# Kernel optimization log

Hardware: AMD Instinct MI355X
Metric: run time of the kernel (lower is better)

## Reference

```python
"""Hybrid bidirectional encoder layer (Hymba-style parallel head groups) applied to two request groups with shared weights.

Each layer:
  mod = silu(c) @ w_ada + b_ada -> (shift1, scale1, gate1, shift2, scale2, gate2)
  h   = RMSNorm(x) * (1 + scale1) + shift1
  p   = h @ w_in                               single combined projection, columns split among head groups
  A   = dilated sliding-window attention (LongNet mixture of dilations (128,1),(512,4),(2048,16), ALiBi, QK-norm),
        the three dilation patterns merged per position with weights proportional to their softmax denominators
  R   = bidirectional RWKV-7 time mixing (forward + backward scan, separate decay / in-context-rate parameters)
  x   = x + gate1 * (concat[A * beta, R] @ w_out)
  h   = RMSNorm(x) * (1 + scale2) + shift2
  x   = x + gate2 * (relu(h @ w_ff1)^2 @ w_ff2)

Inputs : x_prompt (BATCH, SEQ, D_MODEL), x_sample (DEC_BATCH, DEC_SEQ, D_MODEL),
         c_prompt (BATCH, D_MODEL), c_sample (DEC_BATCH, D_MODEL), weights with leading DEPTH axis.
Outputs: (y_prompt (BATCH, SEQ, D_MODEL), y_sample (DEC_BATCH, DEC_SEQ, D_MODEL)).
"""
import jax, jax.numpy as jnp
from jax import lax
import numpy as np

D_MODEL = 1024
BATCH = 1
SEQ = 16384
DEPTH = 1
DEC_BATCH = 32
DEC_SEQ = 2048

HEAD_DIM = 64
ATTN_WIDTH = D_MODEL // 2
ATTN_HEADS = ATTN_WIDTH // HEAD_DIM
RWKV_WIDTH = D_MODEL - ATTN_WIDTH
RWKV_HEADS = RWKV_WIDTH // HEAD_DIM
DECAY_RANK = 64
ICLR_RANK = 64
GATE_RANK = 128
D_FF = 4 * D_MODEL
DILATION_PATTERNS = ((128, 1), (512, 4), (2048, 16))
ATTN_IN = 3 * ATTN_WIDTH
RWKV_IN = 3 * RWKV_WIDTH + 2 * DECAY_RANK + 2 * ICLR_RANK + GATE_RANK
IN_WIDTH = ATTN_IN + RWKV_IN
NORM_EPS = 1e-6
LN_X_EPS = 64e-5
NEG_INF = -1e30


def rmsnorm(x, g):
    x32 = x.astype(jnp.float32)
    y = x32 * lax.rsqrt(jnp.mean(x32 * x32, axis=-1, keepdims=True) + NORM_EPS) * g
    return y.astype(x.dtype)


def alibi_slopes(n_heads):
    return 2.0 ** (-8.0 * (jnp.arange(n_heads, dtype=jnp.float32) + 1.0) / n_heads)


def dilated_band_attention(q, k, v, dil, half, slopes):
    '''q,k,v: (B,S,H,Dh). Each query t attends to t + j*dil for j in [-half, half].
    Positions are regrouped by residue mod dil (stride gather), then a banded attention with
    blocks of `half` queries against 3 neighbouring key blocks is run on each residue sequence.
    Returns normalised output (B,S,H,Dh) f32 and log-sum-exp (B,S,H) f32.'''
    B, S, H, Dh = q.shape
    L = S // dil
    nb = -(-L // half)
    Lp = nb * half
    N = B * dil

    def to_sub(z):
        return z.reshape(B, L, dil, H, Dh).transpose(0, 2, 1, 3, 4).reshape(N, L, H, Dh)

    def band(z):
        zp = jnp.pad(z, ((0, 0), (half, Lp - L + half), (0, 0), (0, 0))).reshape(N, nb + 2, half, H, Dh)
        return jnp.concatenate([zp[:, :-2], zp[:, 1:-1], zp[:, 2:]], axis=2)

    qb = jnp.pad(to_sub(q), ((0, 0), (0, Lp - L), (0, 0), (0, 0))).reshape(N, nb, half, H, Dh)
    kb = band(to_sub(k))
    vb = band(to_sub(v))

    qi = jnp.arange(half)[:, None]
    kj = jnp.arange(3 * half)[None, :]
    rel = kj - half - qi
    kpos = jnp.arange(nb)[:, None, None] * half + kj[None] - half
    valid = (jnp.abs(rel)[None] <= half) & (kpos >= 0) & (kpos < L)
    bias = -(slopes[:, None, None] * (dil * jnp.abs(rel)).astype(jnp.float32))

    s = jnp.einsum('nbqhd,nbkhd->nbhqk', qb, kb).astype(jnp.float32) + bias[None, None]
    s = jnp.where(valid[None, :, None], s, NEG_INF)
    m = jnp.max(s, axis=-1, keepdims=True)
    p = jnp.exp(s - m)
    l = jnp.sum(p, axis=-1)
    o = jnp.einsum('nbhqk,nbkhd->nbqhd', p.astype(vb.dtype), vb).astype(jnp.float32)
    o = o / jnp.swapaxes(l, 2, 3)[..., None]
    lse = jnp.swapaxes(m[..., 0] + jnp.log(l), 2, 3)

    def from_sub(z):
        tail = z.shape[3:]
        z = z.reshape(B, dil, Lp, *tail)[:, :, :L]
        return jnp.swapaxes(z, 1, 2).reshape(B, S, *tail)

    return from_sub(o), from_sub(lse)


def head_rmsnorm(z, g):
    z32 = z.astype(jnp.float32)
    return (z32 * lax.rsqrt(jnp.mean(z32 * z32, axis=-1, keepdims=True) + NORM_EPS) * g).astype(z.dtype)


def attention_mixer(p, q_norm_g, k_norm_g, attn_beta):
    B, S, _ = p.shape
    q, k, v = (z.reshape(B, S, ATTN_HEADS, HEAD_DIM) for z in jnp.split(p, 3, axis=-1))
    q = head_rmsnorm(q, q_norm_g) * (HEAD_DIM ** -0.5)
    k = head_rmsnorm(k, k_norm_g)
    slopes = alibi_slopes(ATTN_HEADS)
    outs, lses = [], []
    for window, dil in DILATION_PATTERNS:
        o, lse = dilated_band_attention(q, k, v, dil, window // (2 * dil), slopes)
        outs.append(o)
        lses.append(lse)
    wts = jax.nn.softmax(jnp.stack(lses), axis=0)
    o = jnp.sum(wts[..., None] * jnp.stack(outs), axis=0)
    return (o.reshape(B, S, ATTN_WIDTH) * attn_beta).astype(p.dtype)


def _rwkv_step(state, inp):
    w, kk, b, k, v, r = inp
    sa = jnp.einsum('dbhvk,dbhk->dbhv', state, kk)
    state = state * w[..., None, :] - sa[..., :, None] * b[..., None, :] + v[..., :, None] * k[..., None, :]
    y = jnp.einsum('dbhvk,dbhk->dbhv', state, r)
    return state, y


def rwkv7_mixer(p, mu_prev, mu_next, w0, w_up, a0, a_up, g_up, k_k, k_a, r_k, ln_x_w, ln_x_b):
    B, S, _ = p.shape
    f32 = jnp.float32
    prev = jnp.pad(p[:, :-1], ((0, 0), (1, 0), (0, 0)))
    nxt = jnp.pad(p[:, 1:], ((0, 0), (0, 1), (0, 0)))
    p = p + mu_prev * (prev - p) + mu_next * (nxt - p)
    cuts = tuple(int(c) for c in np.cumsum([RWKV_WIDTH] * 3 + [DECAY_RANK] * 2 + [ICLR_RANK] * 2))
    r, k, v, wd_f, wd_b, ad_f, ad_b, gd = jnp.split(p, cuts, axis=-1)
    wd = jnp.stack([wd_f, wd_b])
    ad = jnp.stack([ad_f, ad_b])
    w_raw = (w0[:, None, None] + jnp.einsum('dbsr,drc->dbsc', jnp.tanh(wd), w_up)).astype(f32)
    decay = jnp.exp(-jnp.exp(-jax.nn.softplus(-w_raw) - 0.5))
    a = jax.nn.sigmoid((a0[:, None, None] + jnp.einsum('dbsr,drc->dbsc', ad, a_up)).astype(f32))
    g = jax.nn.sigmoid(gd) @ g_up

    def heads(z):
        return z.reshape(*z.shape[:-1], RWKV_HEADS, HEAD_DIM)

    r32, k32, v32 = r.astype(f32), k.astype(f32), v.astype(f32)
    kk = heads(k32 * k_k)
    kk = kk * lax.rsqrt(jnp.maximum(jnp.sum(kk * kk, axis=-1, keepdims=True), 1e-24))
    kd = heads(k32[None] * (1.0 + (a - 1.0) * k_a))
    bd = kk[None] * heads(a)
    rh, vh = heads(r32), heads(v32)

    def both(z):
        return jnp.stack([z, jnp.flip(z, 1)])

    def dirs(z):
        return jnp.stack([z[0], jnp.flip(z[1], 1)])

    seqs = (dirs(heads(decay)), both(kk), dirs(bd), dirs(kd), both(vh), both(rh))
    seqs = tuple(jnp.moveaxis(z, 2, 0) for z in seqs)
    state0 = jnp.zeros((2, B, RWKV_HEADS, HEAD_DIM, HEAD_DIM), f32)
    _, ys = lax.scan(_rwkv_step, state0, seqs)
    ys = jnp.moveaxis(ys, 0, 2)
    y = ys[0] + jnp.flip(ys[1], 1)
    mu = jnp.mean(y, axis=-1, keepdims=True)
    var = jnp.mean(jnp.square(y - mu), axis=-1, keepdims=True)
    yn = ((y - mu) * lax.rsqrt(var + LN_X_EPS)).reshape(B, S, RWKV_WIDTH) * ln_x_w + ln_x_b
    bonus = jnp.sum(rh * (kd[0] + kd[1]) * r_k, axis=-1, keepdims=True) * vh
    out = (yn + bonus.reshape(B, S, RWKV_WIDTH)) * g
    return out.astype(p.dtype)


def encoder_layer(x, c, w_ada, b_ada, g_norm1, g_norm2, w_in, q_norm_g, k_norm_g, attn_beta,
                  mu_prev, mu_next, w0, w_up, a0, a_up, g_up, k_k, k_a, r_k, ln_x_w, ln_x_b,
                  w_out, w_ff1, w_ff2):
    mod = jax.nn.silu(c) @ w_ada + b_ada
    sh1, sc1, gt1, sh2, sc2, gt2 = (m[:, None, :] for m in jnp.split(mod, 6, axis=-1))
    h = rmsnorm(x, g_norm1) * (1.0 + sc1) + sh1
    p = h @ w_in
    attn = attention_mixer(p[..., :ATTN_IN], q_norm_g, k_norm_g, attn_beta)
    rw = rwkv7_mixer(p[..., ATTN_IN:], mu_prev, mu_next, w0, w_up, a0, a_up, g_up,
                     k_k, k_a, r_k, ln_x_w, ln_x_b)
    x = x + gt1 * (jnp.concatenate([attn, rw], axis=-1) @ w_out)
    h = rmsnorm(x, g_norm2) * (1.0 + sc2) + sh2
    x = x + gt2 * (jnp.square(jax.nn.relu(h @ w_ff1)) @ w_ff2)
    return x


def setup_inputs(seed: int = 0) -> dict:
    key = jax.random.key(seed)
    ks = jax.random.split(key, 32)
    f32 = jnp.float32
    L = DEPTH

    def nrm(k, shape, scale):
        return jax.random.normal(k, shape, f32) * scale

    return {
        'x_prompt': nrm(ks[0], (BATCH, SEQ, D_MODEL), 1.0),
        'x_sample': nrm(ks[1], (DEC_BATCH, DEC_SEQ, D_MODEL), 1.0),
        'c_prompt': nrm(ks[2], (BATCH, D_MODEL), 1.0),
        'c_sample': nrm(ks[3], (DEC_BATCH, D_MODEL), 1.0),
        'w_ada': nrm(ks[4], (L, D_MODEL, 6 * D_MODEL), 0.5 * D_MODEL ** -0.5),
        'b_ada': nrm(ks[5], (L, 6 * D_MODEL), 0.02),
        'g_norm1': 1.0 + nrm(ks[6], (L, D_MODEL), 0.02),
        'g_norm2': 1.0 + nrm(ks[7], (L, D_MODEL), 0.02),
        'w_in': nrm(ks[8], (L, D_MODEL, IN_WIDTH), D_MODEL ** -0.5),
        'q_norm_g': 1.0 + nrm(ks[9], (L, HEAD_DIM), 0.02),
        'k_norm_g': 1.0 + nrm(ks[10], (L, HEAD_DIM), 0.02),
        'attn_beta': 1.0 + nrm(ks[11], (L, ATTN_WIDTH), 0.02),
        'mu_prev': jax.random.uniform(ks[12], (L, RWKV_IN), f32, 0.0, 0.5),
        'mu_next': jax.random.uniform(ks[13], (L, RWKV_IN), f32, 0.0, 0.5),
        'w0': jax.random.uniform(ks[14], (L, 2, RWKV_WIDTH), f32, -5.0, 0.0),
        'w_up': nrm(ks[15], (L, 2, DECAY_RANK, RWKV_WIDTH), 0.1),
        'a0': nrm(ks[16], (L, 2, RWKV_WIDTH), 0.5),
        'a_up': nrm(ks[17], (L, 2, ICLR_RANK, RWKV_WIDTH), 0.1),
        'g_up': nrm(ks[18], (L, GATE_RANK, RWKV_WIDTH), GATE_RANK ** -0.5),
        'k_k': 0.85 + nrm(ks[19], (L, RWKV_WIDTH), 0.05),
        'k_a': 1.0 + nrm(ks[20], (L, RWKV_WIDTH), 0.05),
        'r_k': nrm(ks[21], (L, RWKV_HEADS, HEAD_DIM), 0.1),
        'ln_x_w': 1.0 + nrm(ks[22], (L, RWKV_WIDTH), 0.02),
        'ln_x_b': nrm(ks[23], (L, RWKV_WIDTH), 0.02),
        'w_out': nrm(ks[24], (L, D_MODEL, D_MODEL), D_MODEL ** -0.5),
        'w_ff1': nrm(ks[25], (L, D_MODEL, D_FF), D_MODEL ** -0.5),
        'w_ff2': nrm(ks[26], (L, D_FF, D_MODEL), 0.5 * D_FF ** -0.5),
    }


def reference(x_prompt, x_sample, c_prompt, c_sample, w_ada, b_ada, g_norm1, g_norm2, w_in,
              q_norm_g, k_norm_g, attn_beta, mu_prev, mu_next, w0, w_up, a0, a_up, g_up,
              k_k, k_a, r_k, ln_x_w, ln_x_b, w_out, w_ff1, w_ff2):
    y_prompt = x_prompt
    y_sample = x_sample
    for i in range(DEPTH):
        layer_params = (w_ada[i], b_ada[i], g_norm1[i], g_norm2[i], w_in[i], q_norm_g[i], k_norm_g[i],
                        attn_beta[i], mu_prev[i], mu_next[i], w0[i], w_up[i], a0[i], a_up[i], g_up[i],
                        k_k[i], k_a[i], r_k[i], ln_x_w[i], ln_x_b[i], w_out[i], w_ff1[i], w_ff2[i])
        y_prompt = encoder_layer(y_prompt, c_prompt, *layer_params)
        y_sample = encoder_layer(y_sample, c_sample, *layer_params)
    return (y_prompt, y_sample)
```

## Files before the change

kernel.hip:

```cpp
#include <hip/hip_runtime.h>
#include <hip/hip_cooperative_groups.h>
#include <cstdio>
namespace cg = cooperative_groups;

#define LAS __attribute__((address_space(3)))
typedef unsigned short bf16_t;
typedef short bf16x8 __attribute__((ext_vector_type(8)));
typedef float f32x4 __attribute__((ext_vector_type(4)));
typedef float f32x2 __attribute__((ext_vector_type(2)));
typedef unsigned u32x4 __attribute__((ext_vector_type(4)));
typedef unsigned u32x2 __attribute__((ext_vector_type(2)));

constexpr int NTOK = 81920, NP = 16384, SS = 2048, DM = 1024, NSEQ = 33;
constexpr int NIN = 3456, NINP = 3584, DFF = 4096;
constexpr float NORM_EPS = 1e-6f, LNX_EPS = 64e-5f;
constexpr int LDS_BYTES = 131072 + 16;
constexpr int NPH = 12;

constexpr size_t OFF_WIN = 0;
constexpr size_t OFF_WOUT = OFF_WIN + (size_t)NINP * 1024 * 2;
constexpr size_t OFF_WFF1 = OFF_WOUT + (size_t)1024 * 1024 * 2;
constexpr size_t OFF_WFF2 = OFF_WFF1 + (size_t)4096 * 1024 * 2;
constexpr size_t OFF_WL = OFF_WFF2 + (size_t)1024 * 4096 * 2;
constexpr size_t OFF_MOD = OFF_WL + (size_t)2560 * 384 * 2;
constexpr size_t OFF_C = OFF_MOD + (size_t)NSEQ * 6144 * 4;
constexpr size_t OFF_H = OFF_C + (size_t)2 * NTOK * 8 * 4;
constexpr size_t OFF_PR = OFF_H + (size_t)NTOK * 1024 * 2;
constexpr size_t OFF_LORA = OFF_PR + (size_t)NTOK * 1920 * 2;
constexpr size_t OFF_Y = OFF_LORA + (size_t)NTOK * 2048 * 2;
constexpr size_t OFF_SUM = OFF_Y + (size_t)NTOK * 1024 * 2;
constexpr size_t OFF_FLAG = OFF_SUM + (size_t)16 * 64 * 32768;
constexpr size_t OFF_BAR = OFF_FLAG + 256;
constexpr size_t BAR_BYTES = 3456 * 4;
constexpr int XCD_BAR_WORDS_C = 3456;
constexpr size_t WS_END = OFF_BAR + 16384;
constexpr size_t OFF_X5 = OFF_Y;
constexpr size_t OFF_HID = OFF_PR;
static_assert(OFF_HID + (size_t)NTOK * 4096 * 2 <= WS_END, "hid fits");
constexpr size_t OUT_OFF_G = (size_t)NTOK * 1536 * 2;

struct Args {
    const float* in[27];
    float* out;
    unsigned char* ws;
    int ph_lo, ph_hi;
};
enum { I_XP = 0, I_XS, I_CP, I_CS, I_WADA, I_BADA, I_G1, I_G2, I_WIN, I_QG, I_KG, I_BETA, I_MUP, I_MUN, I_W0, I_WUP, I_A0, I_AUP, I_GUP, I_KK, I_KA, I_RK, I_LNW, I_LNB, I_WOUT, I_WFF1, I_WFF2 };

__device__ __forceinline__ float bf2f(bf16_t b) { return __uint_as_float(((unsigned)b) << 16); }
__device__ __forceinline__ bf16_t f2bf(float f) { unsigned u = __float_as_uint(f); u += 0x7FFFu + ((u >> 16) & 1u); return (bf16_t)(u >> 16); }
__device__ __forceinline__ unsigned cvt_pk_bf16(float lo, float hi) { unsigned r; asm volatile("v_cvt_pk_bf16_f32 %0, %1, %2" : "=v"(r) : "v"(lo), "v"(hi)); return r; }
__device__ __forceinline__ float lo_bf(unsigned u) { return __uint_as_float(u << 16); }
__device__ __forceinline__ float hi_bf(unsigned u) { return __uint_as_float(u & 0xffff0000u); }
template <int CTRL> __device__ __forceinline__ float dpp_mov(float x) { return __int_as_float(__builtin_amdgcn_update_dpp(0, __float_as_int(x), CTRL, 0xF, 0xF, true)); }
__device__ __forceinline__ float wave_sum(float v) {
    v += dpp_mov<0xB1>(v); v += dpp_mov<0x4E>(v); v += dpp_mov<0x141>(v); v += dpp_mov<0x140>(v);
    const float s0 = __int_as_float(__builtin_amdgcn_readlane(__float_as_int(v), 0)), s1 = __int_as_float(__builtin_amdgcn_readlane(__float_as_int(v), 16));
    const float s2 = __int_as_float(__builtin_amdgcn_readlane(__float_as_int(v), 32)), s3 = __int_as_float(__builtin_amdgcn_readlane(__float_as_int(v), 48));
    return (s0 + s1) + (s2 + s3);
}
__device__ __forceinline__ float wave_max(float v) {
#pragma unroll
    for (int o = 32; o >= 1; o >>= 1) v = fmaxf(v, __shfl_xor(v, o));
    return v;
}
__device__ __forceinline__ int seq_of_row(int row) { return row < NP ? 0 : 1 + (row - NP) / SS; }

namespace pg8 {
constexpr int BM = 256, BK = 64, HALF = 128, HTB = HALF * BK * 2, STAGE_BYTES = 8 * HTB, NXCD = 8, WGM = 8;
__device__ __forceinline__ int lds_byte(int r, int c) { const int st = (r >> 4) * 2 + (c >> 5), rr = r & 15, cc = c & 31, ob = rr * 64 + cc * 2; return st * 1024 + (ob ^ (((ob >> 9) & 1) << 5)); }
__device__ __forceinline__ void stage_rc(int b, int& R, int& C) { const int st = b / 1024, sb = b % 1024, swz = sb ^ (((sb >> 9) & 1) << 5); R = (st >> 1) * 16 + swz / 64; C = (st & 1) * 32 + (swz % 64) / 2; }
__device__ __forceinline__ int perm32(int rho) { const int n = rho >> 4, i = rho & 15; return 8 * (i >> 2) + 4 * n + (i & 3); }
struct Unit { int pm, pn; };
struct Gemm { const bf16_t* A; const bf16_t* Bt; int M, N, K; };
struct StaticOrder {
    int nM, nN, nwg, G, c;
    __device__ void init(int M, int N, int G_, int c_) { nM = M / BM; nN = N / BM; nwg = nM * nN; G = G_; c = c_; }
    __device__ bool next(int i, Unit& u) const {
        const long L = (long)i * G + c; if (L >= nwg) return false;
        int wgid = (int)L; { const int q = nwg / NXCD, r = nwg % NXCD, xcd = wgid % NXCD, off = wgid / NXCD; wgid = (xcd < r ? xcd * (q + 1) : r * (q + 1) + (xcd - r) * q) + off; }
        const int nig = WGM * nN, gid = wgid / nig, fm = gid * WGM, gsz = (nM - fm) < WGM ? (nM - fm) : WGM;
        u.pm = fm + ((wgid % nig) % gsz); u.pn = (wgid % nig) / gsz; return true;
    }
};

template <class Epi>
__device__ __forceinline__ void gemm_phase(LAS unsigned char* lds, const Gemm g, const StaticOrder& S, const Epi& E) {
// ... 174 lines not shown
                for (int bj = 0; bj < 2; ++bj) { f32x4 v0 = acc[ai][bj][m][0], v1 = acc[ai][bj][m][1];
#pragma unroll
                    for (int j = 0; j < 4; ++j) { const float a = fmaxf(v0[j], 0.f), b = fmaxf(v1[j], 0.f); v0[j] = a * a; v1[j] = b * b; }
                    u32x4 w; w.x = cvt_pk_bf16(v0[0], v0[1]); w.y = cvt_pk_bf16(v0[2], v0[3]); w.z = cvt_pk_bf16(v1[0], v1[1]); w.w = cvt_pk_bf16(v1[2], v1[3]);
                    *(u32x4*)(rowp + bj * 128) = w; } }
    }
};
struct EpiRes {
    static constexpr bool PERM = false, HEADMAP = false;
    float* out; const float* xp; const float* xs; const float* mod; int gate_off;
    __device__ __forceinline__ void operator()(const AccT& acc, const Unit& u, int wr, int wc, int fr, int fq) const {
        const int row0 = u.pm * 256 + wr * 64 + fr, col0 = u.pn * 256 + wc * 32 + 4 * fq;
        const int sq = seq_of_row(u.pm * 256);
        const float* gp = mod + (size_t)sq * 6144 + gate_off + col0;
        f32x4 gv[2][2];
#pragma unroll
        for (int bj = 0; bj < 2; ++bj)
#pragma unroll
            for (int n = 0; n < 2; ++n) gv[bj][n] = *(const f32x4*)(gp + bj * 128 + n * 16);
#pragma unroll
        for (int ai = 0; ai < 2; ++ai)
#pragma unroll
            for (int m = 0; m < 4; ++m) { const int row = row0 + ai * 128 + m * 16;
                float* op = out + (size_t)row * DM + col0;
                const float* rp = xp ? (row < NP ? xp + (size_t)row * DM : xs + (size_t)(row - NP) * DM) + col0 : op;
#pragma unroll
                for (int bj = 0; bj < 2; ++bj)
#pragma unroll
                    for (int n = 0; n < 2; ++n) { const f32x4 r = *(const f32x4*)(rp + bj * 128 + n * 16);
                        *(f32x4*)(op + bj * 128 + n * 16) = r + gv[bj][n] * acc[ai][bj][m][n]; } }
    }
};

__device__ void xpose_tile(LAS float* tile, const float* W, int N, int K, int k0, int n0, bf16_t* Wt) {
    const int tid = threadIdx.x;
#pragma unroll
    for (int i = 0; i < 8; ++i) { const int kk = (tid >> 6) + 8 * i, nn = tid & 63; tile[kk * 65 + nn] = W[(size_t)(k0 + kk) * N + n0 + nn]; }
    __syncthreads();
#pragma unroll
    for (int i = 0; i < 8; ++i) { const int nn = (tid >> 6) + 8 * i, kk = tid & 63; Wt[(size_t)(n0 + nn) * K + k0 + kk] = f2bf(tile[kk * 65 + nn]); }
    __syncthreads();
}
__device__ void phase_prep_weights(const Args& a, LAS unsigned char* lds) {
    LAS float* tile = (LAS float*)lds;
    bf16_t* WIN = (bf16_t*)(a.ws + OFF_WIN); bf16_t* WOUT = (bf16_t*)(a.ws + OFF_WOUT); bf16_t* WFF1 = (bf16_t*)(a.ws + OFF_WFF1); bf16_t* WFF2 = (bf16_t*)(a.ws + OFF_WFF2); bf16_t* WL = (bf16_t*)(a.ws + OFF_WL);
    for (int t = blockIdx.x; t < 3168; t += gridDim.x) {
        if (t < 864) { const int kt = t / 54, ntl = t % 54; xpose_tile(tile, a.in[I_WIN], NIN, 1024, kt * 64, ntl * 64, WIN); }
        else if (t < 1120) { const int u = t - 864; xpose_tile(tile, a.in[I_WOUT], 1024, 1024, (u / 16) * 64, (u % 16) * 64, WOUT); }
        else if (t < 2144) { const int u = t - 1120; xpose_tile(tile, a.in[I_WFF1], 4096, 1024, (u / 64) * 64, (u % 64) * 64, WFF1); }
        else { const int u = t - 2144; xpose_tile(tile, a.in[I_WFF2], 1024, 4096, (u / 16) * 64, (u % 16) * 64, WFF2); }
    }
    const int gtid = blockIdx.x * 512 + threadIdx.x, gn = gridDim.x * 512;
    if (gtid < 64) ((int*)(a.ws + OFF_FLAG))[gtid] = 0;
    if (gtid < XCD_BAR_WORDS_C) ((unsigned*)(a.ws + OFF_BAR))[gtid] = 0u;
    for (int i = gtid; i < 128 * 1024; i += gn) WIN[(size_t)NIN * 1024 + i] = 0;
    for (int i = gtid; i < 2560 * 384; i += gn) {
        const int n = i / 384, kc = i % 384; float v = 0.f;
        if (n < 512) { if (kc < 64) v = a.in[I_WUP][(size_t)(0 * 64 + kc) * 512 + n]; }
        else if (n < 1024) { if (kc >= 64 && kc < 128) v = a.in[I_WUP][(size_t)(1 * 64 + kc - 64) * 512 + (n - 512)]; }
        else if (n < 1536) { if (kc >= 128 && kc < 192) v = a.in[I_AUP][(size_t)(0 * 64 + kc - 128) * 512 + (n - 1024)]; }
        else if (n < 2048) { if (kc >= 192 && kc < 256) v = a.in[I_AUP][(size_t)(1 * 64 + kc - 192) * 512 + (n - 1536)]; }
        else { if (kc >= 256) v = a.in[I_GUP][(size_t)(kc - 256) * 512 + (n - 2048)]; }
        WL[i] = f2bf(v);
    }
}
__device__ void phase_mod(const Args& a, LAS unsigned char* lds) {
    float* MOD = (float*)(a.ws + OFF_MOD);
    const int wave = threadIdx.x >> 6, lane = threadIdx.x & 63;
    LAS float* sl = (LAS float*)lds + wave * (64 * 36);
    for (int it = blockIdx.x; it < 96; it += gridDim.x) {
        const int j0 = it * 64;
        float acc[36];
#pragma unroll
        for (int b = 0; b < 36; ++b) acc[b] = 0.f;
        for (int half = 0; half < 2; ++half) {
            const int k0 = wave * 128 + half * 64;
#pragma unroll 1
            for (int b = 0; b < 36; ++b) { float sv = 0.f;
                if (b < NSEQ) { const float c = (b == 0) ? a.in[I_CP][k0 + lane] : a.in[I_CS][(size_t)(b - 1) * DM + k0 + lane]; sv = c / (1.f + __expf(-c)); }
                sl[lane * 36 + b] = sv; }
            asm volatile("s_waitcnt lgkmcnt(0)" ::: "memory");
#pragma unroll 1
            for (int k = 0; k < 64; ++k) { const float wv = a.in[I_WADA][(size_t)(k0 + k) * 6144 + j0 + lane];
                const LAS f32x4* sp = (const LAS f32x4*)(sl + k * 36);
#pragma unroll
                for (int q = 0; q < 9; ++q) { const f32x4 s4 = sp[q]; acc[4 * q] += s4[0] * wv; acc[4 * q + 1] += s4[1] * wv; acc[4 * q + 2] += s4[2] * wv; acc[4 * q + 3] += s4[3] * wv; } }
            asm volatile("s_waitcnt lgkmcnt(0)" ::: "memory");
        }
        __syncthreads();
        LAS float* ex = (LAS float*)lds;
#pragma unroll
        for (int b = 0; b < NSEQ; ++b) ex[wave * (NSEQ * 64) + b * 64 + lane] = acc[b];
        __syncthreads();
        for (int idx = threadIdx.x; idx < NSEQ * 64; idx += 512) { float sm = a.in[I_BADA][j0 + (idx & 63)];
#pragma unroll
            for (int w = 0; w < 8; ++w) sm += ex[w * (NSEQ * 64) + idx];
            MOD[(size_t)(idx >> 6) * 6144 + j0 + (idx & 63)] = sm; }
        __syncthreads();
    }
}

__device__ void phase_norm(const Args& a, const float* xp, const float* xs, const float* g, int sh_off, int sc_off) {
    const float* MOD = (const float*)(a.ws + OFF_MOD); bf16_t* H = (bf16_t*)(a.ws + OFF_H);
    const int wave = threadIdx.x >> 6, lane = threadIdx.x & 63;
    for (int row = blockIdx.x * 8 + wave; row < NTOK; row += gridDim.x * 8) {
        const float* xr = (row < NP) ? xp + (size_t)row * DM : xs + (size_t)(row - NP) * DM;
        const float* mr = MOD + (size_t)seq_of_row(row) * 6144;
// ... 234 lines not shown
#pragma unroll
        for (int u = 0; u < 4; ++u) {
            const LAS f32x4* V4 = (const LAS f32x4*)(wl + u * 384);
            f32x4 k4[4];
#pragma unroll
            for (int j = 0; j < 4; ++j) k4[j] = V4[16 + kq * 4 + j];
            float sa[4];
#pragma unroll
            for (int i = 0; i < 4; ++i) { f32x2 a2 = (f32x2){0.f, 0.f};
#pragma unroll
                for (int j = 0; j < 4; ++j) { a2 += St[i][2 * j] * (f32x2){k4[j][0], k4[j][1]}; a2 += St[i][2 * j + 1] * (f32x2){k4[j][2], k4[j][3]}; }
                sa[i] = quad_sum(a2[0] + a2[1]); }
            f32x4 w4[4], b4[4], d4[4], r4[4];
#pragma unroll
            for (int j = 0; j < 4; ++j) { w4[j] = V4[kq * 4 + j]; b4[j] = V4[32 + kq * 4 + j]; if (MODE == 0) { d4[j] = V4[48 + kq * 4 + j]; r4[j] = V4[64 + kq * 4 + j]; } }
            f32x4 vr = (f32x4){0.f, 0.f, 0.f, 0.f};
            if (MODE == 0) vr = V4[80 + qd];
            float yv[4];
#pragma unroll
            for (int i = 0; i < 4; ++i) {
                const f32x2 nsa = (f32x2){-sa[i], -sa[i]}, vv2 = (f32x2){vr[i], vr[i]};
                f32x2 y2 = (f32x2){0.f, 0.f};
#pragma unroll
                for (int j = 0; j < 4; ++j) {
                    f32x2 ta = nsa * (f32x2){b4[j][0], b4[j][1]}, tb = nsa * (f32x2){b4[j][2], b4[j][3]};
                    if (MODE == 0) { ta += vv2 * (f32x2){d4[j][0], d4[j][1]}; tb += vv2 * (f32x2){d4[j][2], d4[j][3]}; }
                    St[i][2 * j] = St[i][2 * j] * (f32x2){w4[j][0], w4[j][1]} + ta; St[i][2 * j + 1] = St[i][2 * j + 1] * (f32x2){w4[j][2], w4[j][3]} + tb;
                    if (MODE == 0) { y2 += St[i][2 * j] * (f32x2){r4[j][0], r4[j][1]}; y2 += St[i][2 * j + 1] * (f32x2){r4[j][2], r4[j][3]}; }
                }
                yv[i] = y2[0] + y2[1];
            }
            if (MODE == 0 && emit) {
#pragma unroll
                for (int i = 0; i < 4; ++i) yv[i] = quad_sum(yv[i]);
                const int t = t0 + sd * (ib + u);
                if (kq == 0) { u32x2 w; w.x = cvt_pk_bf16(yv[0], yv[1]); w.y = cvt_pk_bf16(yv[2], yv[3]);
                    *(u32x2*)(Y + ((size_t)dir * NTOK + row0 + t) * 512 + h * 64 + 4 * qd) = w; }
            }
        }
        asm volatile("s_waitcnt lgkmcnt(0)" ::: "memory");
#pragma unroll
        for (int u = 0; u < 4; ++u) { nr[u] = pr_[u]; nk[u] = pk_[u]; nv[u] = pv_[u]; lw[u] = pw_[u]; la[u] = pa_[u]; }
    }
#undef SCAN_LOADS
    if (endp) {
#pragma unroll
        for (int i = 0; i < 4; ++i)
#pragma unroll
            for (int k2 = 0; k2 < 8; ++k2) *(f32x2*)(endp + (4 * qd + i) * 64 + kq * 16 + 2 * k2) = St[i][k2];
    }
}
__device__ __forceinline__ float* sum_slot(const Args& a, int chain, int seg, int which) { return (float*)(a.ws + OFF_SUM) + ((size_t)(chain * NSEGP + seg) * 2 + which) * 4096; }

__device__ void phase_scan_pass1(const Args& a, LAS unsigned char* lds) {
    const int wave = threadIdx.x >> 6;
    LAS float* wl = (LAS float*)(lds + wave * 16384);
    const int njobs = 16 * (NSEGP - 1) * 2;
    for (int j = blockIdx.x * 8 + wave; j < njobs; j += gridDim.x * 8) {
        const int chain = j / ((NSEGP - 1) * 2), rem = j % ((NSEGP - 1) * 2), seg = rem >> 1, mode = rem & 1;
        if (mode) scan_job<1>(a, wl, 0, NP, chain >> 1, chain & 1, seg * SEG, SEG, nullptr, sum_slot(a, chain, seg, 0), false);
        else scan_job<0>(a, wl, 0, NP, chain >> 1, chain & 1, seg * SEG, SEG, nullptr, sum_slot(a, chain, seg, 1), false);
    }
}
__device__ void combine_chain(const Args& a, LAS unsigned char* lds, int chain, int q) {
    LAS float* Ss = (LAS float*)lds;
    LAS float* Ps = (LAS float*)(lds + 8192);
    const int tid = threadIdx.x, vl = tid >> 5, v = 16 * q + vl, kb = (tid & 31) * 2;
    { const float* q0 = sum_slot(a, chain, 0, 1);
      for (int i = tid; i < 1024; i += 512) Ss[(i >> 6) * 65 + (i & 63)] = q0[(16 * q + (i >> 6)) * 64 + (i & 63)]; }
    f32x4 np0, np1; f32x2 nc;
    { const float* pj = sum_slot(a, chain, 1, 0); const float* qj = sum_slot(a, chain, 1, 1);
      np0 = *(const f32x4*)(pj + tid * 4); np1 = *(const f32x4*)(pj + 2048 + tid * 4); nc = *(const f32x2*)(qj + v * 64 + kb); }
    for (int j = 1; j < NSEGP - 1; ++j) {
        float* qj = sum_slot(a, chain, j, 1);
        *(LAS f32x4*)(Ps + tid * 4) = np0; *(LAS f32x4*)(Ps + 2048 + tid * 4) = np1;
        f32x2 c = nc;
        if (j + 1 < NSEGP - 1) { const float* pn = sum_slot(a, chain, j + 1, 0); const float* qn = sum_slot(a, chain, j + 1, 1);
            np0 = *(const f32x4*)(pn + tid * 4); np1 = *(const f32x4*)(pn + 2048 + tid * 4); nc = *(const f32x2*)(qn + v * 64 + kb); }
        __syncthreads();
#pragma unroll 16
        for (int m = 0; m < 64; ++m) { const float sv = Ss[vl * 65 + m]; const f32x2 p = *(const LAS f32x2*)(Ps + m * 64 + kb); c += sv * p; }
        __syncthreads();
        *(f32x2*)(qj + v * 64 + kb) = c;
        Ss[vl * 65 + kb] = c[0]; Ss[vl * 65 + kb + 1] = c[1];
    }
    __threadfence();
    __syncthreads();
    if (tid == 0) __hip_atomic_fetch_add((int*)(a.ws + OFF_FLAG) + chain, 1, __ATOMIC_RELEASE, __HIP_MEMORY_SCOPE_AGENT);
    __syncthreads();
}
__device__ void rwkv_out_slice(const Args& a, int row0, int h);
struct CoopJob { int row0, S, h, dir, i0; const float* startp; };
__device__ void scan_coop(const Args& a, LAS unsigned char* lds, const CoopJob jA, const CoopJob jB, int n) {
    const bf16_t* PR = (const bf16_t*)(a.ws + OFF_PR); const bf16_t* LORA = (const bf16_t*)(a.ws + OFF_LORA);
    bf16_t* Y = (bf16_t*)(a.ws + OFF_Y); float* CB = (float*)(a.ws + OFF_C);
    const int wave = __builtin_amdgcn_readfirstlane(threadIdx.x >> 6), lane = threadIdx.x & 63, c = wave >> 2, rg = wave & 3, qd = lane >> 2, kq = lane & 3;
    const int row0 = c ? jB.row0 : jA.row0, S = c ? jB.S : jA.S, h = c ? jB.h : jA.h, dir = c ? jB.dir : jA.dir, i0 = c ? jB.i0 : jA.i0;
    const float* startp = c ? jB.startp : jA.startp;
    LAS float* buf = (LAS float*)lds + c * (2 * 8 * 384);
    const int ch = h * 64 + lane;
    const float mpr_r = a.in[I_MUP][ch], mnx_r = a.in[I_MUN][ch], mpr_k = a.in[I_MUP][512 + ch], mnx_k = a.in[I_MUN][512 + ch], mpr_v = a.in[I_MUP][1024 + ch], mnx_v = a.in[I_MUN][1024 + ch];
    const float kkc = a.in[I_KK][ch], kac = a.in[I_KA][ch], rkc = a.in[I_RK][ch];
    const float w0c = a.in[I_W0][dir * 512 + ch], a0c = a.in[I_A0][dir * 512 + ch];
    const int myrow = 16 * rg + qd;
    f32x2 St[8];
#pragma unroll
    for (int k2 = 0; k2 < 8; ++k2) St[k2] = startp ? *(const f32x2*)(startp + myrow * 64 + kq * 16 + 2 * k2) : (f32x2){0.f, 0.f};
    const int sd = dir ? -1 : 1, t0 = dir ? S - 1 - i0 : i0;
    bf16_t lr[2][3], lk[2][3], lv[2][3], lw[2], la[2];
    const bf16_t* prp = PR + (size_t)(row0 + t0 + sd * rg) * 1920 + ch;
    const bf16_t* lop = LORA + (size_t)(row0 + t0 + sd * rg) * 2048 + dir * 512 + ch;
    float* cbp = CB + ((size_t)dir * NTOK + row0 + t0 + sd * rg) * 8 + h;
    bf16_t* ypw = Y + ((size_t)dir * NTOK + row0 + t0) * 512 + h * 64 + myrow;
    const long rstep = (long)sd * 1920, lstep = (long)sd * 2048;
// ... 170 lines not shown
    for (;;) {
        sum = 0u; cnt = 0u; mine = 0u;
#pragma unroll
        for (unsigned j = 0; j < 16; ++j) { const unsigned c = xb_ld(&bar[XB_XCNT(j)]); sum += c; cnt += (c > 0u) ? 1u : 0u; mine = (j == x) ? c : mine; }
        if (sum == G) break;
        __builtin_amdgcn_s_sleep(1);
        if ((++sp & 255u) == 0u) { if (xb_ld(&bar[XB_TMO])) break; if (sp > XB_SPIN_CAP) { atomicAdd(&bar[XB_TMO], 1u); break; } }
    }
    nloc = mine > 0u ? mine : 1u; nx = cnt > 0u ? cnt : 1u;
}
__device__ __forceinline__ void xcd_barrier(const XcdBarrier& b) {
    asm volatile("s_waitcnt vmcnt(0)" ::: "memory");
    __syncthreads();
    if (threadIdx.x == 0) {
        unsigned* bar = b.bar;
        __builtin_amdgcn_s_waitcnt(0);
        unsigned nloc = b.st[0], nx = b.st[1];
        if (nloc == 0u) { xcd_barrier_complete(bar, b.x, nloc, nx); b.st[0] = nloc; b.st[1] = nx; }
        const unsigned old = xb_add(&bar[XB_XSUB(b.x)], 1u);
        const unsigned gen = old / nloc;
        if (old + 1u == (gen + 1u) * nloc) {
            __builtin_amdgcn_fence(__ATOMIC_RELEASE, "agent");
            asm volatile("s_waitcnt vmcnt(0)" ::: "memory");
            const unsigned og = xb_add(&bar[XB_TOP], 1u);
            const unsigned tg = og / nx;
            if (og + 1u == (tg + 1u) * nx) xb_add(&bar[XB_TOPGEN], 1u);
            else XB_SPIN(xb_ld(&bar[XB_TOPGEN]) == tg, bar);
            __builtin_amdgcn_fence(__ATOMIC_ACQUIRE, "agent");
            xb_add(&bar[XB_XGEN(b.x)], 1u);
            asm volatile("s_waitcnt vmcnt(0)" ::: "memory");
        } else {
            XB_SPIN(xb_ld(&bar[XB_XGEN(b.x)]) == gen, bar);
            __builtin_amdgcn_fence(__ATOMIC_ACQUIRE, "agent");
            asm volatile("s_waitcnt vmcnt(0)" ::: "memory");
        }
    }
    __syncthreads();
}

template <class Epi>
__device__ __forceinline__ void run_gemm(LAS unsigned char* lds, const bf16_t* A, const bf16_t* Bt, int N, int K, const Epi& E) {
    pg8::Gemm g; g.A = A; g.Bt = Bt; g.M = NTOK; g.N = N; g.K = K;
    pg8::StaticOrder S; S.init(NTOK, N, (int)gridDim.x, (int)blockIdx.x);
    pg8::gemm_phase<Epi>(lds, g, S, E);
}

__global__ void __launch_bounds__(512, 2) mega(Args a) {
    extern __shared__ __attribute__((aligned(16))) unsigned char shm[];
    LAS unsigned char* lds = (LAS unsigned char*)shm;
    cg::grid_group grid = cg::this_grid();
    volatile LAS unsigned* xst = (volatile LAS unsigned*)(lds + 131072);
    if (threadIdx.x == 0) { xst[0] = 0u; xst[1] = 0u; }
    __syncthreads();
    XcdBarrier xb; xb.bar = (unsigned*)(a.ws + OFF_BAR); xb.x = 0u; xb.st = xst;
#ifndef PHMASK
#define PHMASK 0xFFF
#endif
#ifndef DUP
#define DUP 0
#endif
#define PHASE(k, body) if (a.ph_lo <= (k) && (k) < a.ph_hi) { if ((k) != a.ph_lo) { if ((k) == 1) { grid.sync(); xb = xcd_barrier_post((unsigned*)(a.ws + OFF_BAR), xst); } else xcd_barrier(xb); } if constexpr ((PHMASK >> (k)) & 1) { body } }
    PHASE(0, phase_prep_weights(a, lds); phase_mod(a, lds); if (DUP & 8) { phase_prep_weights(a, lds); phase_mod(a, lds); })
    PHASE(1, phase_norm(a, a.in[I_XP], a.in[I_XS], a.in[I_G1], 0, 1024); if (DUP & 32) phase_norm(a, a.in[I_XP], a.in[I_XS], a.in[I_G1], 0, 1024);)
    PHASE(2, EpiIn E; E.QKV = (bf16_t*)a.out; E.PR = (bf16_t*)(a.ws + OFF_PR); E.qg = a.in[I_QG]; E.kg = a.in[I_KG];
             run_gemm(lds, (const bf16_t*)(a.ws + OFF_H), (const bf16_t*)(a.ws + OFF_WIN), NINP, 1024, E); if (DUP & 16) run_gemm(lds, (const bf16_t*)(a.ws + OFF_H), (const bf16_t*)(a.ws + OFF_WIN), NINP, 1024, E);)
    PHASE(3, phase_post_in(a); if (DUP & 64) { for (int q = 0; q < 10; ++q) grid.sync(); })
    PHASE(4, EpiLora E; E.LORA = (bf16_t*)(a.ws + OFF_LORA); E.G = (bf16_t*)((unsigned char*)a.out + OUT_OFF_G); E.w0 = a.in[I_W0]; E.a0 = a.in[I_A0];
             run_gemm(lds, (const bf16_t*)(a.ws + OFF_X5), (const bf16_t*)(a.ws + OFF_WL), 2560, 384, E);)
    PHASE(5, phase_attn(a, lds); if (DUP & 1) phase_attn(a, lds); phase_scan_pass1(a, lds); if (DUP & 4) phase_scan_pass1(a, lds);)
    PHASE(6, phase_scan_main(a, lds, true); if (DUP & 2) phase_scan_main(a, lds, false);)
    PHASE(7, phase_rwkv_out(a); if (DUP & 32) phase_rwkv_out(a);)
    PHASE(8, EpiRes E; E.out = a.out; E.xp = a.in[I_XP]; E.xs = a.in[I_XS]; E.mod = (const float*)(a.ws + OFF_MOD); E.gate_off = 2048;
             run_gemm(lds, (const bf16_t*)(a.ws + OFF_H), (const bf16_t*)(a.ws + OFF_WOUT), 1024, 1024, E);)
    PHASE(9, phase_norm(a, a.out, a.out + (size_t)NP * DM, a.in[I_G2], 3072, 4096);)
    PHASE(10, EpiFf1 E; E.HID = (bf16_t*)(a.ws + OFF_HID);
             run_gemm(lds, (const bf16_t*)(a.ws + OFF_H), (const bf16_t*)(a.ws + OFF_WFF1), DFF, 1024, E); if (DUP & 16) run_gemm(lds, (const bf16_t*)(a.ws + OFF_H), (const bf16_t*)(a.ws + OFF_WFF1), DFF, 1024, E);)
    PHASE(11, EpiRes E; E.out = a.out; E.xp = nullptr; E.xs = nullptr; E.mod = (const float*)(a.ws + OFF_MOD); E.gate_off = 5120;
             run_gemm(lds, (const bf16_t*)(a.ws + OFF_HID), (const bf16_t*)(a.ws + OFF_WFF2), 1024, DFF, E);)
}

#ifndef N_LAUNCHES
#define N_LAUNCHES 1
#endif

extern "C" void kernel_launch(void* const* d_in, const int* in_sizes, int n_in, void* d_out, int out_size, void* d_ws, size_t ws_size, hipStream_t stream) {
    static int grid = 0;
    if (grid == 0) {
        if (n_in != 27 || out_size != NTOK * DM || ws_size < WS_END) { fprintf(stderr, "kernel_launch: unexpected shapes (n_in %d out %d ws %zu need %zu)\n", n_in, out_size, ws_size, (size_t)WS_END); grid = -1; return; }
        int dev = 0, cus = 0, per_cu = 0;
        hipGetDevice(&dev);
        hipDeviceGetAttribute(&cus, hipDeviceAttributeMultiprocessorCount, dev);
        hipFuncSetAttribute((const void*)mega, hipFuncAttributeMaxDynamicSharedMemorySize, LDS_BYTES);
        hipOccupancyMaxActiveBlocksPerMultiprocessor(&per_cu, (const void*)mega, 512, LDS_BYTES);
        if (per_cu < 1) { fprintf(stderr, "kernel_launch: occupancy query says %d blocks/CU\n", per_cu); per_cu = 1; }
        grid = cus * per_cu;
        (void)hipGetLastError();
    }
    if (grid < 0) return;
    Args a{};
    for (int i = 0; i < 27; ++i) a.in[i] = (const float*)d_in[i];
    a.out = (float*)d_out; a.ws = (unsigned char*)d_ws;
    if (N_LAUNCHES == 1) {
        a.ph_lo = 0; a.ph_hi = NPH;
        void* args[] = {&a};
        hipError_t e = hipLaunchCooperativeKernel((const void*)mega, dim3(grid), dim3(512), args, LDS_BYTES, stream);
        if (e != hipSuccess) fprintf(stderr, "cooperative launch failed: %s (grid %d)\n", hipGetErrorString(e), grid);
    } else {
        for (int ph = 0; ph < NPH; ++ph) {
            a.ph_lo = ph; a.ph_hi = ph + 1;
            void* args[] = {&a};
            hipError_t e = hipLaunchCooperativeKernel((const void*)mega, dim3(grid), dim3(512), args, LDS_BYTES, stream);
            if (e != hipSuccess) fprintf(stderr, "cooperative launch failed: %s (grid %d)\n", hipGetErrorString(e), grid);
        }
    }
}
```

Baseline: 5.381 ms.

## Fuse scan pass-1 P and Q segment transforms into one job split by row halves

Pass 1 of the segmented RWKV scan used to run two separate jobs per segment, one producing the P (transition) matrix and one the Q (accumulated state) summary, each recomputing the same per-token decay, key and rate values. The new scan_job_pq computes both summaries in a single pass, and splits the work over rows with a half index instead of by summary type. Loads and the token preprocessing are therefore shared, at the cost of more registers per lane for the two state tiles. Separately, the cross-XCD barrier words are now zeroed by a hipMemsetAsync before launch instead of in-kernel after a grid.sync, so the barrier-post setup moves out of phase 1.

```diff
diff --git a/kernel.hip b/kernel.hip
--- a/kernel.hip
+++ b/kernel.hip
@@ -32,7 +32,6 @@
 constexpr size_t OFF_FLAG = OFF_SUM + (size_t)16 * 64 * 32768;
 constexpr size_t OFF_BAR = OFF_FLAG + 256;
 constexpr size_t BAR_BYTES = 3456 * 4;
-constexpr int XCD_BAR_WORDS_C = 3456;
 constexpr size_t WS_END = OFF_BAR + 16384;
 constexpr size_t OFF_X5 = OFF_Y;
 constexpr size_t OFF_HID = OFF_PR;
@@ -313,7 +312,6 @@
     }
     const int gtid = blockIdx.x * 512 + threadIdx.x, gn = gridDim.x * 512;
     if (gtid < 64) ((int*)(a.ws + OFF_FLAG))[gtid] = 0;
-    if (gtid < XCD_BAR_WORDS_C) ((unsigned*)(a.ws + OFF_BAR))[gtid] = 0u;
     for (int i = gtid; i < 128 * 1024; i += gn) WIN[(size_t)NIN * 1024 + i] = 0;
     for (int i = gtid; i < 2560 * 384; i += gn) {
         const int n = i / 384, kc = i % 384; float v = 0.f;
@@ -654,14 +652,97 @@
 }
 __device__ __forceinline__ float* sum_slot(const Args& a, int chain, int seg, int which) { return (float*)(a.ws + OFF_SUM) + ((size_t)(chain * NSEGP + seg) * 2 + which) * 4096; }
 
+__device__ void scan_job_pq(const Args& a, LAS float* wl, int row0, int S, int h, int dir, int i0, int n, int half, float* endP, float* endQ) {
+    const bf16_t* PR = (const bf16_t*)(a.ws + OFF_PR); const bf16_t* LORA = (const bf16_t*)(a.ws + OFF_LORA);
+    const int lane = threadIdx.x & 63, ch = h * 64 + lane, qd = lane >> 2, kq = lane & 3;
+    const float mpr_k = a.in[I_MUP][512 + ch], mnx_k = a.in[I_MUN][512 + ch], mpr_v = a.in[I_MUP][1024 + ch], mnx_v = a.in[I_MUN][1024 + ch];
+    const float kkc = a.in[I_KK][ch], kac = a.in[I_KA][ch];
+    const float w0c = a.in[I_W0][dir * 512 + ch], a0c = a.in[I_A0][dir * 512 + ch];
+    f32x2 Sp[2][8], Sq[2][8];
+#pragma unroll
+    for (int i = 0; i < 2; ++i)
+#pragma unroll
+        for (int k2 = 0; k2 < 8; ++k2) { const int r = 4 * qd + 2 * half + i, c = kq * 16 + 2 * k2; Sp[i][k2] = (f32x2){r == c ? 1.f : 0.f, r == c + 1 ? 1.f : 0.f}; Sq[i][k2] = (f32x2){0.f, 0.f}; }
+    const int sd = dir ? -1 : 1;
+    const int t0 = dir ? S - 1 - i0 : i0;
+    float kb = 0.f, vb = 0.f, kc, vc, ka = 0.f, va = 0.f;
+    { const bf16_t* p = PR + (size_t)(row0 + t0) * 1920 + ch; kc = bf2f(p[512]); vc = bf2f(p[1024]);
+      const int tb = t0 - sd, ta = t0 + sd;
+      if (tb >= 0 && tb < S) { const bf16_t* q = PR + (size_t)(row0 + tb) * 1920 + ch; kb = bf2f(q[512]); vb = bf2f(q[1024]); }
+      if (ta >= 0 && ta < S) { const bf16_t* q = PR + (size_t)(row0 + ta) * 1920 + ch; ka = bf2f(q[512]); va = bf2f(q[1024]); } }
+    bf16_t nk[4], nv[4], lw[4], la[4];
+#define PQ_LOADS(IB, K_, V_, W_, A_) _Pragma("unroll") for (int u = 0; u < 4; ++u) { const int t = t0 + sd * ((IB) + u), t2 = t + 2 * sd; const bool ok = (t2 >= 0 && t2 < S); \
+            const bf16_t* p = PR + (size_t)(row0 + (ok ? t2 : t)) * 1920 + ch; \
+            K_[u] = ok ? p[512] : (bf16_t)0; V_[u] = ok ? p[1024] : (bf16_t)0; \
+            const bf16_t* lp = LORA + (size_t)(row0 + t) * 2048 + dir * 512 + ch; W_[u] = lp[0]; A_[u] = lp[1024]; }
+    PQ_LOADS(0, nk, nv, lw, la)
+    for (int ib = 0; ib < n; ib += 4) {
+        bf16_t pk_[4], pv_[4], pw_[4], pa_[4];
+        { const int ibn = (ib + 4 < n) ? ib + 4 : ib; PQ_LOADS(ibn, pk_, pv_, pw_, pa_) }
+#pragma unroll
+        for (int u = 0; u < 4; ++u) {
+            const float kp = dir ? ka : kb, kn = dir ? kb : ka, vp = dir ? va : vb, vn = dir ? vb : va;
+            const float k = kc + mpr_k * (kp - kc) + mnx_k * (kn - kc);
+            const float v = vc + mpr_v * (vp - vc) + mnx_v * (vn - vc);
+            const float wraw = bf2f(lw[u]) + w0c, apre = bf2f(la[u]) + a0c;
+            const float w = __expf(-0.60653066f * __builtin_amdgcn_rcpf(1.f + __expf(-wraw)));
+            const float av = __builtin_amdgcn_rcpf(1.f + __expf(-apre));
+            const float kkr = k * kkc; const float ssq = wave_sum(kkr * kkr);
+            const float kk = kkr * rsqrtf(fmaxf(ssq, 1e-24f));
+            const float kd = k * (1.f + (av - 1.f) * kac);
+            const float bb = kk * av;
+            LAS float* o = wl + u * 384;
+            o[lane] = w; o[64 + lane] = kk; o[128 + lane] = bb; o[192 + lane] = kd; o[320 + lane] = v;
+            kb = kc; vb = vc; kc = ka; vc = va; ka = bf2f(nk[u]); va = bf2f(nv[u]);
+        }
+        asm volatile("s_waitcnt lgkmcnt(0)" ::: "memory");
+#pragma unroll
+        for (int u = 0; u < 4; ++u) {
+            const LAS f32x4* V4 = (const LAS f32x4*)(wl + u * 384);
+            __builtin_amdgcn_sched_barrier(0);
+            f32x4 k4[4], w4[4], b4[4], d4[4];
+#pragma unroll
+            for (int j = 0; j < 4; ++j) k4[j] = V4[16 + kq * 4 + j];
+            float sap[2], saq[2];
+#pragma unroll
+            for (int i = 0; i < 2; ++i) { f32x2 ap = (f32x2){0.f, 0.f}, aq = (f32x2){0.f, 0.f};
+#pragma unroll
+                for (int j = 0; j < 4; ++j) { ap += Sp[i][2 * j] * (f32x2){k4[j][0], k4[j][1]}; ap += Sp[i][2 * j + 1] * (f32x2){k4[j][2], k4[j][3]};
+                                              aq += Sq[i][2 * j] * (f32x2){k4[j][0], k4[j][1]}; aq += Sq[i][2 * j + 1] * (f32x2){k4[j][2], k4[j][3]}; }
+                sap[i] = quad_sum(ap[0] + ap[1]); saq[i] = quad_sum(aq[0] + aq[1]); }
+            __builtin_amdgcn_sched_barrier(0);
+#pragma unroll
+            for (int j = 0; j < 4; ++j) { w4[j] = V4[kq * 4 + j]; b4[j] = V4[32 + kq * 4 + j]; d4[j] = V4[48 + kq * 4 + j]; }
+            const f32x4 vr = V4[80 + qd];
+#pragma unroll
+            for (int i = 0; i < 2; ++i) {
+                const float vsel = half ? (i ? vr[3] : vr[2]) : (i ? vr[1] : vr[0]);
+                const f32x2 nsp = (f32x2){-sap[i], -sap[i]}, nsq = (f32x2){-saq[i], -saq[i]}, vv2 = (f32x2){vsel, vsel};
+#pragma unroll
+                for (int j = 0; j < 4; ++j) {
+                    const f32x2 blo = (f32x2){b4[j][0], b4[j][1]}, bhi = (f32x2){b4[j][2], b4[j][3]}, wlo = (f32x2){w4[j][0], w4[j][1]}, whi = (f32x2){w4[j][2], w4[j][3]};
+                    Sp[i][2 * j] = Sp[i][2 * j] * wlo + nsp * blo; Sp[i][2 * j + 1] = Sp[i][2 * j + 1] * whi + nsp * bhi;
+                    Sq[i][2 * j] = Sq[i][2 * j] * wlo + (vv2 * (f32x2){d4[j][0], d4[j][1]} + nsq * blo); Sq[i][2 * j + 1] = Sq[i][2 * j + 1] * whi + (vv2 * (f32x2){d4[j][2], d4[j][3]} + nsq * bhi);
+                }
+            }
+        }
+        asm volatile("s_waitcnt lgkmcnt(0)" ::: "memory");
+#pragma unroll
+        for (int u = 0; u < 4; ++u) { nk[u] = pk_[u]; nv[u] = pv_[u]; lw[u] = pw_[u]; la[u] = pa_[u]; }
+    }
+#undef PQ_LOADS
+#pragma unroll
+    for (int i = 0; i < 2; ++i)
+#pragma unroll
+        for (int k2 = 0; k2 < 8; ++k2) { *(f32x2*)(endP + (4 * qd + 2 * half + i) * 64 + kq * 16 + 2 * k2) = Sp[i][k2]; *(f32x2*)(endQ + (4 * qd + 2 * half + i) * 64 + kq * 16 + 2 * k2) = Sq[i][k2]; }
+}
 __device__ void phase_scan_pass1(const Args& a, LAS unsigned char* lds) {
     const int wave = threadIdx.x >> 6;
     LAS float* wl = (LAS float*)(lds + wave * 16384);
     const int njobs = 16 * (NSEGP - 1) * 2;
     for (int j = blockIdx.x * 8 + wave; j < njobs; j += gridDim.x * 8) {
-        const int chain = j / ((NSEGP - 1) * 2), rem = j % ((NSEGP - 1) * 2), seg = rem >> 1, mode = rem & 1;
-        if (mode) scan_job<1>(a, wl, 0, NP, chain >> 1, chain & 1, seg * SEG, SEG, nullptr, sum_slot(a, chain, seg, 0), false);
-        else scan_job<0>(a, wl, 0, NP, chain >> 1, chain & 1, seg * SEG, SEG, nullptr, sum_slot(a, chain, seg, 1), false);
+        const int chain = j / ((NSEGP - 1) * 2), rem = j % ((NSEGP - 1) * 2), seg = rem >> 1, half = rem & 1;
+        scan_job_pq(a, wl, 0, NP, chain >> 1, chain & 1, seg * SEG, SEG, half, sum_slot(a, chain, seg, 0), sum_slot(a, chain, seg, 1));
     }
 }
 __device__ void combine_chain(const Args& a, LAS unsigned char* lds, int chain, int q) {
@@ -938,14 +1019,14 @@
     volatile LAS unsigned* xst = (volatile LAS unsigned*)(lds + 131072);
     if (threadIdx.x == 0) { xst[0] = 0u; xst[1] = 0u; }
     __syncthreads();
-    XcdBarrier xb; xb.bar = (unsigned*)(a.ws + OFF_BAR); xb.x = 0u; xb.st = xst;
+    const XcdBarrier xb = xcd_barrier_post((unsigned*)(a.ws + OFF_BAR), xst);
 #ifndef PHMASK
 #define PHMASK 0xFFF
 #endif
 #ifndef DUP
 #define DUP 0
 #endif
-#define PHASE(k, body) if (a.ph_lo <= (k) && (k) < a.ph_hi) { if ((k) != a.ph_lo) { if ((k) == 1) { grid.sync(); xb = xcd_barrier_post((unsigned*)(a.ws + OFF_BAR), xst); } else xcd_barrier(xb); } if constexpr ((PHMASK >> (k)) & 1) { body } }
+#define PHASE(k, body) if (a.ph_lo <= (k) && (k) < a.ph_hi) { if ((k) != a.ph_lo) { if ((k) == 1) grid.sync(); else xcd_barrier(xb); } if constexpr ((PHMASK >> (k)) & 1) { body } }
     PHASE(0, phase_prep_weights(a, lds); phase_mod(a, lds); if (DUP & 8) { phase_prep_weights(a, lds); phase_mod(a, lds); })
     PHASE(1, phase_norm(a, a.in[I_XP], a.in[I_XS], a.in[I_G1], 0, 1024); if (DUP & 32) phase_norm(a, a.in[I_XP], a.in[I_XS], a.in[I_G1], 0, 1024);)
     PHASE(2, EpiIn E; E.QKV = (bf16_t*)a.out; E.PR = (bf16_t*)(a.ws + OFF_PR); E.qg = a.in[I_QG]; E.kg = a.in[I_KG];
@@ -983,6 +1064,7 @@
         (void)hipGetLastError();
     }
     if (grid < 0) return;
+    if (hipMemsetAsync((char*)d_ws + OFF_BAR, 0, BAR_BYTES, stream) != hipSuccess) { fprintf(stderr, "kernel_launch: memset of the barrier words failed\n"); return; }
     Args a{};
     for (int i = 0; i < 27; ++i) a.in[i] = (const float*)d_in[i];
     a.out = (float*)d_out; a.ws = (unsigned char*)d_ws;
```

Result: no change. 5.357 ms (-0.5%).
